# Performance work log

Hardware: AMD Instinct MI355X
Metric: run time of the kernel (lower is better)

The kernel has to match this reference:

```python
import math
import jax, jax.numpy as jnp
from jax import lax


D_MODEL = 2048
BATCH = 2
SEQ = 16384
DEPTH = 2
DEC_BATCH = 16
DEC_SEQ = 32
PAST_LEN = 2048

CHUNK = 64
N_A_LAYERS = DEPTH // 2
N_B_LAYERS = DEPTH - N_A_LAYERS
SSM_GROUP = 16
N_GROUPS = D_MODEL // SSM_GROUP
SSM_STATE = 64
SCAN_BLOCK = CHUNK
N_HEADS = 8
HEAD_DIM = D_MODEL // (2 * N_HEADS)
V_DIM = 2 * HEAD_DIM
ROT_DIM = HEAD_DIM // 4
ROPE_THETA = 500000.0
Q_BLOCK = 128
D_FF = 5632
CONV_W = 3
PLE_DIM = 256
EPS = 1e-6
SUBLN_EPS = 1e-5


def _rmsnorm(x, g, eps=EPS):
    xf = x.astype(jnp.float32)
    y = xf * lax.rsqrt(jnp.mean(xf * xf, axis=-1, keepdims=True) + eps)
    return (y * g.astype(jnp.float32)).astype(x.dtype)


def _rope_partial(x, pos):
    half = ROT_DIM // 2
    inv = ROPE_THETA ** (-jnp.arange(half, dtype=jnp.float32) * 2.0 / ROT_DIM)
    ang = pos.astype(jnp.float32)[:, None] * inv[None, :]
    cos = jnp.cos(ang)[None, :, None, None, :]
    sin = jnp.sin(ang)[None, :, None, None, :]
    xf = x.astype(jnp.float32)
    x1 = xf[..., :half]
    x2 = xf[..., half:ROT_DIM]
    out = jnp.concatenate([x1 * cos - x2 * sin, x2 * cos + x1 * sin, xf[..., ROT_DIM:]], axis=-1)
    return out.astype(x.dtype)


def _s5_scan(u, s_re, s_im, a_re, a_im, log_dt, b_re, b_im, c_re, c_im, d_skip):
    f32 = jnp.float32
    bt, L, _ = u.shape
    uf = u.astype(f32).reshape(bt, L, N_GROUPS, SSM_GROUP)
    a_re = a_re.astype(f32)
    a_im = a_im.astype(f32)
    dt = jnp.exp(log_dt.astype(f32))[:, None]
    mag = jnp.exp(a_re * dt)
    lb_re = mag * jnp.cos(a_im * dt)
    lb_im = mag * jnp.sin(a_im * dt)
    den = a_re * a_re + a_im * a_im
    n_re = lb_re - 1.0
    k_re = (n_re * a_re + lb_im * a_im) / den
    k_im = (lb_im * a_re - n_re * a_im) / den
    b_re = b_re.astype(f32)
    b_im = b_im.astype(f32)
    bb_re = k_re[..., None] * b_re - k_im[..., None] * b_im
    bb_im = k_re[..., None] * b_im + k_im[..., None] * b_re
    c_re = c_re.astype(f32)
    c_im = c_im.astype(f32)
    blk = SCAN_BLOCK if L % SCAN_BLOCK == 0 else L
    nb = L // blk
    ub = uf.reshape(bt, nb, blk, N_GROUPS, SSM_GROUP).swapaxes(0, 1)
    a_blk_re = jnp.broadcast_to(lb_re, (bt, blk, N_GROUPS, SSM_STATE))
    a_blk_im = jnp.broadcast_to(lb_im, (bt, blk, N_GROUPS, SSM_STATE))

    def combine(e1, e2):
        a1r, a1i, b1r, b1i = e1
        a2r, a2i, b2r, b2i = e2
        return (a2r * a1r - a2i * a1i,
                a2r * a1i + a2i * a1r,
                a2r * b1r - a2i * b1i + b2r,
                a2r * b1i + a2i * b1r + b2i)

    def step(carry, ut):
        xr0, xi0 = carry
        bu_re = jnp.einsum('blgc,gpc->blgp', ut, bb_re)
        bu_im = jnp.einsum('blgc,gpc->blgp', ut, bb_im)
        pr, pi, sr, si = lax.associative_scan(combine, (a_blk_re, a_blk_im, bu_re, bu_im), axis=1)
        xr = sr + pr * xr0[:, None] - pi * xi0[:, None]
        xi = si + pr * xi0[:, None] + pi * xr0[:, None]
        y = jnp.einsum('blgp,gcp->blgc', xr, c_re) - jnp.einsum('blgp,gcp->blgc', xi, c_im)
        return (xr[:, -1], xi[:, -1]), y

    (fr, fi), ys = lax.scan(step, (s_re.astype(f32), s_im.astype(f32)), ub)
    y = ys.swapaxes(0, 1).reshape(bt, L, D_MODEL) + uf.reshape(bt, L, D_MODEL) * d_skip.astype(f32)
    return y.astype(u.dtype), fr, fi


def _glu(y, w_glu):
    g = jax.nn.gelu(y)
    z = g @ w_glu
    return z[..., :D_MODEL] * jax.nn.sigmoid(z[..., D_MODEL:])


def _conv_ffn(h, conv0, g, w_up, conv_w, conv_b, w_down):
    L = h.shape[1]
    z = _rmsnorm(h, g) @ w_up
    zp = jnp.concatenate([conv0.astype(z.dtype), z], axis=1)
    c = conv_b
    for k in range(CONV_W):
        c = c + conv_w[k] * zp[:, k:k + L]
    out = (jax.nn.silu(c[..., D_FF:]) * c[..., :D_FF]) @ w_down
    return out, zp[:, -(CONV_W - 1):]


def _ple(h, p_i, g, w_gate, w_proj):
    return h + (p_i @ w_proj) * jax.nn.sigmoid(_rmsnorm(h, g) @ w_gate)


def _shared_kv(h, pos, g, w_k, w_v):
    bt, L, _ = h.shape
    n = _rmsnorm(h, g)
    k = _rope_partial((n @ w_k).reshape(bt, L, N_HEADS, 2, HEAD_DIM), pos)
    v = (n @ w_v).reshape(bt, L, N_HEADS, V_DIM)
    return k, v


def _diff_attend(q, k, v, q_cid, k_cid, lam):
    f32 = jnp.float32
    scale = HEAD_DIM ** -0.5
    kf = k.astype(f32)
    vf = v.astype(f32)

    def block(args):
        qb, cb = args
        s = jnp.einsum('bqhcd,bkhcd->bhcqk', qb.astype(f32), kf) * scale
        mask = k_cid[None, :] <= cb[:, None]
        s = jnp.where(mask, s, -jnp.inf)
        pr = jax.nn.softmax(s, axis=-1)
        a = pr[:, :, 0] - lam * pr[:, :, 1]
        return jnp.einsum('bhqk,bkhv->bqhv', a, vf)

    bq, sq = q.shape[:2]
    if sq > Q_BLOCK and sq % Q_BLOCK == 0:
        nb = sq // Q_BLOCK
        qb = q.reshape(bq, nb, Q_BLOCK, N_HEADS, 2, HEAD_DIM).swapaxes(0, 1)
        cb = q_cid.reshape(nb, Q_BLOCK)
        o = lax.map(block, (qb, cb))
        return o.swapaxes(0, 1).reshape(bq, sq, N_HEADS, V_DIM)
    return block((q, q_cid))


def _diff_attn(u, pos, k_all, v_all, layer_idx, w_q, lq1, lk1, lq2, lk2, g_sub, w_o):
    bt, L, _ = u.shape
    f32 = jnp.float32
    q = _rope_partial((u @ w_q).reshape(bt, L, N_HEADS, 2, HEAD_DIM), pos)
    lam_init = 0.8 - 0.6 * math.exp(-0.3 * layer_idx)
    lam = (jnp.exp(jnp.sum(lq1.astype(f32) * lk1.astype(f32)))
           - jnp.exp(jnp.sum(lq2.astype(f32) * lk2.astype(f32))) + lam_init)
    k_cid = jnp.arange(k_all.shape[1], dtype=jnp.int32) // CHUNK
    o = _diff_attend(q, k_all, v_all, pos // CHUNK, k_cid, lam)
    o = _rmsnorm(o, g_sub, SUBLN_EPS) * (1.0 - lam_init)
    return o.reshape(bt, L, N_HEADS * V_DIM).astype(u.dtype) @ w_o


def _run_group(x, p, pos0, ssm_re0, ssm_im0, conv0, k_cache, v_cache, W):
    bt, L, _ = x.shape
    pos = pos0 + jnp.arange(L, dtype=jnp.int32)
    h = x
    ssm_re, ssm_im, conv_new = [], [], []
    k_rows = v_rows = k_all = v_all = None
    for i in range(DEPTH):
        u = _rmsnorm(h, W['norm_mix'][i])
        if i < N_A_LAYERS:
            y, sr, si = _s5_scan(u, ssm_re0[i], ssm_im0[i], W['ssm_a_re'][i], W['ssm_a_im'][i],
                                 W['ssm_log_dt'][i], W['ssm_b_re'][i], W['ssm_b_im'][i],
                                 W['ssm_c_re'][i], W['ssm_c_im'][i], W['ssm_d'][i])
            ssm_re.append(sr)
            ssm_im.append(si)
            h = h + _glu(y, W['w_glu'][i])
        else:
            if i == N_A_LAYERS:
                k_rows, v_rows = _shared_kv(h, pos, W['norm_kv'], W['w_k'], W['w_v'])
                if k_cache is None:
                    k_all, v_all = k_rows, v_rows
                else:
                    kc = k_cache.reshape(bt, k_cache.shape[1], N_HEADS, 2, HEAD_DIM).astype(k_rows.dtype)
                    k_all = jnp.concatenate([kc, k_rows], axis=1)
                    v_all = jnp.concatenate([v_cache.astype(v_rows.dtype), v_rows], axis=1)
            j = i - N_A_LAYERS
            h = h + _diff_attn(u, pos, k_all, v_all, i, W['w_q'][j], W['lambda_q1'][j],
                               W['lambda_k1'][j], W['lambda_q2'][j], W['lambda_k2'][j],
                               W['norm_sub'][j], W['w_o'][j])
        f, cs = _conv_ffn(h, conv0[i], W['norm_ffn'][i], W['w_up'][i], W['conv_w'][i],
                          W['conv_b'][i], W['w_down'][i])
        conv_new.append(cs)
        h = h + f
        h = _ple(h, p[i], W['norm_ple'][i], W['w_ple_gate'][i], W['w_ple_proj'][i])
    y = _rmsnorm(h, W['norm_final'])
    k_out = k_rows.reshape(bt, L, N_HEADS, 2 * HEAD_DIM)
    return y, jnp.stack(ssm_re), jnp.stack(ssm_im), jnp.stack(conv_new), k_out, v_rows


def setup_inputs(seed: int = 0) -> dict:
    key = jax.random.key(seed)
    ks = iter(jax.random.split(key, 48))
    f32 = jnp.float32

    def nrm(shape, scale=1.0):
        return jax.random.normal(next(ks), shape, f32) * scale

    def gain(shape):
        return 1.0 + nrm(shape, 0.02)

    qk = N_HEADS * 2 * HEAD_DIM
    vd = N_HEADS * V_DIM
    n_idx = jnp.arange(SSM_STATE, dtype=f32)
    return {
        'x_prompt': nrm((BATCH, SEQ, D_MODEL)),
        'x_sample': nrm((DEC_BATCH, DEC_SEQ, D_MODEL)),
        'state_ssm_re': nrm((N_A_LAYERS, DEC_BATCH, N_GROUPS, SSM_STATE), 0.5),
        'state_ssm_im': nrm((N_A_LAYERS, DEC_BATCH, N_GROUPS, SSM_STATE), 0.5),
        'state_conv': nrm((DEPTH, DEC_BATCH, CONV_W - 1, 2 * D_FF)),
        'cache_k': nrm((DEC_BATCH, PAST_LEN, N_HEADS, 2 * HEAD_DIM)),
        'cache_v': nrm((DEC_BATCH, PAST_LEN, N_HEADS, V_DIM)),
        'p_prompt': nrm((DEPTH, BATCH, SEQ, PLE_DIM)),
        'p_sample': nrm((DEPTH, DEC_BATCH, DEC_SEQ, PLE_DIM)),
        'norm_mix': gain((DEPTH, D_MODEL)),
        'ssm_a_re': -0.5 * jnp.exp(nrm((N_A_LAYERS, N_GROUPS, SSM_STATE), 0.02)),
        'ssm_a_im': math.pi * n_idx + nrm((N_A_LAYERS, N_GROUPS, SSM_STATE), 0.01),
        'ssm_log_dt': jax.random.uniform(next(ks), (N_A_LAYERS, N_GROUPS), f32,
                                         math.log(1e-3), math.log(1e-1)),
        'ssm_b_re': nrm((N_A_LAYERS, N_GROUPS, SSM_STATE, SSM_GROUP), (2 * SSM_GROUP) ** -0.5),
        'ssm_b_im': nrm((N_A_LAYERS, N_GROUPS, SSM_STATE, SSM_GROUP), (2 * SSM_GROUP) ** -0.5),
        'ssm_c_re': nrm((N_A_LAYERS, N_GROUPS, SSM_GROUP, SSM_STATE), SSM_STATE ** -0.5),
        'ssm_c_im': nrm((N_A_LAYERS, N_GROUPS, SSM_GROUP, SSM_STATE), SSM_STATE ** -0.5),
        'ssm_d': nrm((N_A_LAYERS, D_MODEL)),
        'w_glu': nrm((N_A_LAYERS, D_MODEL, 2 * D_MODEL), D_MODEL ** -0.5),
        'norm_kv': gain((D_MODEL,)),
        'w_k': nrm((D_MODEL, qk), D_MODEL ** -0.5),
        'w_v': nrm((D_MODEL, vd), D_MODEL ** -0.5),
        'w_q': nrm((N_B_LAYERS, D_MODEL, qk), D_MODEL ** -0.5),
        'lambda_q1': nrm((N_B_LAYERS, HEAD_DIM), 0.1),
        'lambda_k1': nrm((N_B_LAYERS, HEAD_DIM), 0.1),
        'lambda_q2': nrm((N_B_LAYERS, HEAD_DIM), 0.1),
        'lambda_k2': nrm((N_B_LAYERS, HEAD_DIM), 0.1),
        'norm_sub': gain((N_B_LAYERS, V_DIM)),
        'w_o': nrm((N_B_LAYERS, vd, D_MODEL), vd ** -0.5),
        'norm_ffn': gain((DEPTH, D_MODEL)),
        'w_up': nrm((DEPTH, D_MODEL, 2 * D_FF), D_MODEL ** -0.5),
# ... rest of the reference not shown
```

## Files before the change

kernel.hip:

```cpp
#include <hip/hip_runtime.h>
#include <cstdio>
#include <cstdint>

#ifndef MK_N_LAUNCHES
#define MK_N_LAUNCHES 1
#endif

#ifndef PROBE_ATT2
#define PROBE_ATT2 0
#endif
#ifndef PROBE_UP2
#define PROBE_UP2 0
#endif
#ifndef PROBE_G2
#define PROBE_G2 0
#endif
#ifndef PROBE_SSM2
#define PROBE_SSM2 0
#endif
#ifndef PROBE_MFMA
#define PROBE_MFMA 0
#endif
#ifndef PROBE_FF2
#define PROBE_FF2 0
// ... 572 lines not shown
            const unsigned tg = og / nx;
            if (og + 1u == (tg + 1u) * nx) xb_add(&bar[XB_TOPGEN], 1u);
            else XB_SPIN(xb_ld(&bar[XB_TOPGEN]) == tg, bar);
            __builtin_amdgcn_fence(__ATOMIC_ACQUIRE, "agent");
            xb_add(&bar[XB_XGEN(b.x)], 1u);
            asm volatile("s_waitcnt vmcnt(0)" ::: "memory");
        } else {
            XB_SPIN(xb_ld(&bar[XB_XGEN(b.x)]) == gen, bar);
            __builtin_amdgcn_fence(__ATOMIC_ACQUIRE, "agent");
            asm volatile("s_waitcnt vmcnt(0)" ::: "memory");
        }
    }
    __syncthreads();
}

namespace att {
constexpr float SCALE = 0.08838834764831845f, THR = 8.f;
constexpr int NW = 8, QBLK = 32, KVBLK = 64, QB = NW * QBLK, D = 128;
constexpr int SHM_V = KVBLK * D * 2, SHM_K = KVBLK * D * 2;
constexpr int LDS_ATT = 2 * SHM_V + 2 * SHM_K + NW * 64 * 4;
constexpr int QS = DM, KS = DM, OS = 2 * DM;
template <class A, class Bt> struct same_t { static constexpr bool v = false; };
template <class A> struct same_t<A, A> { static constexpr bool v = true; };
#define KSWZ(row, colB) ((row) * 256 + ((colB) ^ (((row) & 7) << 4)))
#define SBAR() __builtin_amdgcn_sched_barrier(0)
__device__ __forceinline__ int v_st(int k, int c) { const int kk = (k & ~0xC) | ((k & 4) << 1) | ((k & 8) >> 1); return ((kk >> 3) * 4 + (c >> 5)) * 512 + ((kk & 7) * 32 + (c & 31)) * 2; }
__device__ __forceinline__ int v_rd_base(int lane) { return ((lane & 3) << 3) | (((lane >> 2) & 3) << 6) | (((lane >> 4) & 1) << 5) | (((lane >> 5) & 1) << 8); }
constexpr int v_rd_off(int d0, int ks, int half) { return d0 * 512 + ks * 4096 + half * 2048; }
__device__ __forceinline__ int crow(int r, int hi) { return (r & 3) + 8 * (r >> 2) + 4 * hi; }
__device__ __forceinline__ unsigned cvtpk(float lo, float hi) { unsigned r; asm volatile("v_cvt_pk_bf16_f32 %0, %1, %2" : "=v"(r) : "v"(lo), "v"(hi)); return r; }
__device__ __forceinline__ bf16x8 pack8(f32x4 a, f32x4 b) { u32x4 w = {cvtpk(a[0], a[1]), cvtpk(a[2], a[3]), cvtpk(b[0], b[1]), cvtpk(b[2], b[3])}; return *reinterpret_cast<bf16x8*>(&w); }
template <class T> __device__ __forceinline__ bf16x8 load8(const T* p) {
    if constexpr (same_t<T, float>::v) { return pack8(*(const f32x4*)p, *(const f32x4*)(p + 4)); }
    else { return *reinterpret_cast<const bf16x8*>(p); }
}
__device__ __forceinline__ void partialSM(f32x16& p0, f32x16& p1, float& m_reg, float& mn, float& alpha) {
    float pmax;
    asm("v_max3_f32 %0, %1, %2, %3" : "=v"(pmax) : "v"(p0[0]), "v"(p0[1]), "v"(p0[2]));
#pragma unroll
    for (int r = 3; r < 15; r += 2) asm("v_max3_f32 %0, %0, %1, %2" : "+v"(pmax) : "v"(p0[r]), "v"(p0[r + 1]));
    asm("v_max3_f32 %0, %0, %1, %2" : "+v"(pmax) : "v"(p0[15]), "v"(p1[0]));
#pragma unroll
    for (int r = 1; r < 15; r += 2) asm("v_max3_f32 %0, %0, %1, %2" : "+v"(pmax) : "v"(p1[r]), "v"(p1[r + 1]));
    asm("v_max_f32 %0, %0, %1" : "+v"(pmax) : "v"(p1[15]));
    { auto rr = __builtin_amdgcn_permlane32_swap(__float_as_uint(pmax), __float_as_uint(pmax), false, false);
      asm("v_max_f32 %0, %1, %2" : "=v"(pmax) : "v"(__uint_as_float(rr[0])), "v"(__uint_as_float(rr[1]))); }
    constexpr float C2 = 1.4426950408889634f * SCALE;
    if (__builtin_expect(__all((pmax - m_reg) * SCALE <= THR), 1)) { mn = m_reg; alpha = 1.f; }
    else { mn = fmaxf(m_reg, pmax); alpha = __builtin_amdgcn_exp2f((m_reg - mn) * C2); m_reg = mn; }
    const float mnL = -mn * C2;
    for (int r = 0; r < 16; ++r) p0[r] = fmaf(p0[r], C2, mnL); for (int r = 0; r < 16; ++r) p1[r] = fmaf(p1[r], C2, mnL);
    for (int r = 0; r < 16; ++r) p0[r] = __builtin_amdgcn_exp2f(p0[r]);
}
__device__ __forceinline__ void partialSM2(f32x16& p0, f32x16& p1, float& mnL, float& mthr, float& alpha) {
    float pmax;
    asm("v_max3_f32 %0, %1, %2, %3" : "=v"(pmax) : "v"(p0[0]), "v"(p0[1]), "v"(p0[2]));
#pragma unroll
    for (int r = 3; r < 15; r += 2) asm("v_max3_f32 %0, %0, %1, %2" : "+v"(pmax) : "v"(p0[r]), "v"(p0[r + 1]));
    asm("v_max3_f32 %0, %0, %1, %2" : "+v"(pmax) : "v"(p0[15]), "v"(p1[0]));
#pragma unroll
    for (int r = 1; r < 15; r += 2) asm("v_max3_f32 %0, %0, %1, %2" : "+v"(pmax) : "v"(p1[r]), "v"(p1[r + 1]));
    asm("v_max_f32 %0, %0, %1" : "+v"(pmax) : "v"(p1[15]));
    { auto rr = __builtin_amdgcn_permlane32_swap(__float_as_uint(pmax), __float_as_uint(pmax), false, false);
      asm("v_max_f32 %0, %1, %2" : "=v"(pmax) : "v"(__uint_as_float(rr[0])), "v"(__uint_as_float(rr[1]))); }
    constexpr float C2 = 1.4426950408889634f * SCALE;
    if (__builtin_expect(__all(pmax <= mthr), 1)) { alpha = 1.f; }
    else { const float m_old = mnL * (-1.f / C2), mn = fmaxf(m_old, pmax); alpha = __builtin_amdgcn_exp2f((m_old - mn) * C2); mnL = -mn * C2; mthr = mn + THR / SCALE; }
    for (int r = 0; r < 16; ++r) p0[r] = fmaf(p0[r], C2, mnL); for (int r = 0; r < 16; ++r) p1[r] = fmaf(p1[r], C2, mnL);
    for (int r = 0; r < 16; ++r) p0[r] = __builtin_amdgcn_exp2f(p0[r]);
}
__device__ __forceinline__ void finishSM(f32x16& p0, f32x16& p1, float alpha, float& l_reg, bf16x8& pa0, bf16x8& pa1, bf16x8& pa2, bf16x8& pa3) {
    for (int r = 0; r < 16; ++r) p1[r] = __builtin_amdgcn_exp2f(p1[r]);
    float ps = 0; for (int r = 0; r < 16; ++r) ps += p0[r]; for (int r = 0; r < 16; ++r) ps += p1[r];
    { auto rr = __builtin_amdgcn_permlane32_swap(__float_as_uint(ps), __float_as_uint(ps), false, false);
      ps = __uint_as_float(rr[0]) + __uint_as_float(rr[1]); }
    l_reg = l_reg * alpha + ps;
#define PK4(P, B_, OUT) do { unsigned a0 = cvtpk(P[B_+0], P[B_+1]), a1 = cvtpk(P[B_+2], P[B_+3]);                          \
        unsigned b0 = cvtpk(P[B_+4], P[B_+5]), b1 = cvtpk(P[B_+6], P[B_+7]);                                             \
        auto r0 = __builtin_amdgcn_permlane32_swap(a0, b0, false, false); auto r1 = __builtin_amdgcn_permlane32_swap(a1, b1, false, false); \
        u32x4 w = {r0[0], r1[0], r0[1], r1[1]}; OUT = *reinterpret_cast<bf16x8*>(&w); } while (0)
    PK4(p0, 0, pa0); PK4(p0, 8, pa1); PK4(p1, 0, pa2); PK4(p1, 8, pa3);
#undef PK4
}
template <int KB>
__device__ __forceinline__ void qkt(f32x16& p0, f32x16& p1, const char* K_lds, int r32, int hi, const bf16x8* qr) {
    p0 = f32x16{}; p1 = f32x16{};
    const char* kb[4];
#pragma unroll
    for (int dd = 0; dd < 4; ++dd) kb[dd] = K_lds + KB * SHM_K + KSWZ(r32, (dd * 16 + hi * 8) * 2);
#pragma unroll
    for (int d0 = 0; d0 < 8; ++d0) { const char* a = kb[d0 & 3] + (d0 >> 2) * 128;
        bf16x8 b0 = *reinterpret_cast<const bf16x8*>(a);
        bf16x8 b1 = *reinterpret_cast<const bf16x8*>(a + 32 * 256);
        p0 = __builtin_amdgcn_mfma_f32_32x32x16_bf16(b0, qr[d0], p0, 0, 0, 0);
        p1 = __builtin_amdgcn_mfma_f32_32x32x16_bf16(b1, qr[d0], p1, 0, 0, 0); }
}
template <int VB>
__device__ __forceinline__ void pv_tile(f32x16* o, int vb0, bf16x8 pa0, bf16x8 pa1, bf16x8 pa2, bf16x8 pa3) {
#define TRRD(dst, off) asm volatile("ds_read_b64_tr_b16 %0, %1 offset:%2" : "=&v"(dst) : "v"(vb0), "i"(off) : "memory")
#define PV_D0(d0) do { s16x4 l0, l1, l2, l3, h0, h1, h2, h3; constexpr int b_ = VB * SHM_V + v_rd_off(d0, 0, 0); \
        TRRD(l0, b_); TRRD(h0, b_ + 2048); TRRD(l1, b_ + 4096); TRRD(h1, b_ + 6144); TRRD(l2, b_ + 8192); TRRD(h2, b_ + 10240); TRRD(l3, b_ + 12288); TRRD(h3, b_ + 14336); \
        asm volatile("s_waitcnt lgkmcnt(0)" ::: "memory"); SBAR();   \
        o[d0] = __builtin_amdgcn_mfma_f32_32x32x16_bf16(pa0, (bf16x8){l0[0], l0[1], l0[2], l0[3], h0[0], h0[1], h0[2], h0[3]}, o[d0], 0, 0, 0);   \
        o[d0] = __builtin_amdgcn_mfma_f32_32x32x16_bf16(pa1, (bf16x8){l1[0], l1[1], l1[2], l1[3], h1[0], h1[1], h1[2], h1[3]}, o[d0], 0, 0, 0);   \
        o[d0] = __builtin_amdgcn_mfma_f32_32x32x16_bf16(pa2, (bf16x8){l2[0], l2[1], l2[2], l2[3], h2[0], h2[1], h2[2], h2[3]}, o[d0], 0, 0, 0);   \
        o[d0] = __builtin_amdgcn_mfma_f32_32x32x16_bf16(pa3, (bf16x8){l3[0], l3[1], l3[2], l3[3], h3[0], h3[1], h3[2], h3[3]}, o[d0], 0, 0, 0); } while (0)
    PV_D0(0); PV_D0(1); PV_D0(2); PV_D0(3);
#undef PV_D0
#undef TRRD
}

template <class TIn> struct BlockRef { const TIn* Q; const TIn* K; const TIn* V; const TIn* Kt; const TIn* Vt; bf16_t* O; int P0, nt, nrows, pad; };
template <class TIn> struct Seam {
    bf16x8 qr[8];
    bf16x8 st_v0, st_v1, st_k0, st_k1; f32x4 sf0, sf1, sf2, sf3;
    f32x4 tq[16];
};
template <bool SMP, class TIn> __device__ __forceinline__ const TIn* kvrow(const TIn* p, const TIn* pt, int k0, int rr, int sc) {
    if (SMP && k0 >= PAST) return pt + (unsigned)((rr < DSEQ ? rr : DSEQ - 1) * KS + sc);
    return p + (unsigned)((k0 + rr) * KS + sc);
}
#define VMW() asm volatile("s_waitcnt vmcnt(0)" ::: "memory")
// ... 68 lines not shown
#pragma unroll
        for (int d0 = 0; d0 < 8; ++d0) S.qr[d0] = load8<TIn>(nxt.Q + (unsigned)((wid * QBLK + r32) * QS + d0 * 16 + hi * 8)); }
    SBAR();
    finishSM(pA0, pA1, alA, l_reg, pa0, pa1, pa2, pa3); SBAR();
    if constexpr (F32) {
#pragma unroll
        for (int e = 8; e < 16; ++e) S.tq[e] = *(const f32x4*)QROW(e); SBAR(); }
#undef QROW
    pv_tile<0>(o, vb0, pa0, pa1, pa2, pa3);
    if (even) { MASKT(pB0, pB1, NT - 1); partialSM(pB0, pB1, m_reg, mnB, alB); __syncthreads(); RESC(alB);
        finishSM(pB0, pB1, alB, l_reg, pa0, pa1, pa2, pa3); SBAR(); pv_tile<1>(o, vb0, pa0, pa1, pa2, pa3); }
    SBAR(); SEAM_K0();
    if (hi == 0) li_l[r32] = l_reg; asm volatile("s_waitcnt lgkmcnt(0)" ::: "memory");
    float rli[16];
#pragma unroll
    for (int r = 0; r < 16; ++r) rli[r] = __builtin_amdgcn_rcpf(li_l[crow(r, hi)]);
    bf16_t* Ow = cur.O;
    const bool st_ok = wid * QBLK < cur.nrows;
#pragma unroll
    for (int r = 0; r < 16; ++r) { const int orow = crow(r, hi);
#pragma unroll
        for (int d0 = 0; d0 < 4; ++d0) { const float v = o[d0][r] * rli[r];
            const float vn = __shfl_xor(v, 1);
            if (st_ok && (r32 & 1) == 0) *(unsigned*)(Ow + (unsigned)((wid * QBLK + orow) * OS + d0 * 32 + r32)) = cvtpk(v, vn); } }
    if constexpr (F32) {
#pragma unroll
        for (int d0 = 0; d0 < 8; ++d0) S.qr[d0] = pack8(S.tq[2 * d0], S.tq[2 * d0 + 1]); }
    __syncthreads();
#undef RESC
#undef KBASE
#undef MASKT
#undef SEAM_K0
#undef HALF_STEP
}
#undef VMW
#undef VMWN
#undef SLOAD_H
#undef SWRITE_HK
#undef SWRITE_HV
#undef SWRITE_H
#undef SLOAD_F
#undef SWRITE_KF
#undef SWRITE_VF
}

namespace datt {
using att::crow; using att::cvtpk; using att::partialSM; using att::finishSM;
constexpr int SHM_V = 64 * 256 * 2, SHM_K = 64 * 128 * 2, L_V = 0, L_K = 2 * SHM_V, L_WS = 2 * SHM_V + 2 * SHM_K;
constexpr int QS = DM, KS = DM, OS = 2 * DM;
__device__ __forceinline__ int v_st2(int k, int c) { const int kk = (k & ~0xC) | ((k & 4) << 1) | ((k & 8) >> 1); return ((kk >> 3) * 8 + (c >> 5)) * 512 + ((kk & 7) * 32 + (c & 31)) * 2; }
struct DRef { const bf16_t* Q; const bf16_t* K; const bf16_t* V; bf16_t* O; int P0, pad; };
struct DSeam { bf16x8 qr[8]; };
template <int KB>
__device__ __forceinline__ void qkt(f32x16& p0, f32x16& p1, const LAS char* const* kb, const bf16x8* qr) {
    p0 = f32x16{}; p1 = f32x16{};
#define KRD(set, d0) do { const LAS char* a_ = kb[(d0) & 3] + (KB * SHM_K + ((d0) >> 2) * 128); set[0] = *reinterpret_cast<const LAS bf16x8*>(a_); set[1] = *reinterpret_cast<const LAS bf16x8*>(a_ + 32 * 256); } while (0)
#define KMM(set, d0) do { p0 = __builtin_amdgcn_mfma_f32_32x32x16_bf16(set[0], qr[d0], p0, 0, 0, 0); p1 = __builtin_amdgcn_mfma_f32_32x32x16_bf16(set[1], qr[d0], p1, 0, 0, 0); } while (0)
    bf16x8 ka[2], kc[2];
    KRD(ka, 0); KRD(kc, 1); SBAR();
    KMM(ka, 0); SBAR(); KRD(ka, 2); SBAR();
    KMM(kc, 1); SBAR(); KRD(kc, 3); SBAR();
    KMM(ka, 2); SBAR(); KRD(ka, 4); SBAR();
    KMM(kc, 3); SBAR(); KRD(kc, 5); SBAR();
    KMM(ka, 4); SBAR(); KRD(ka, 6); SBAR();
    KMM(kc, 5); SBAR(); KRD(kc, 7); SBAR();
    KMM(ka, 6); SBAR();
    KMM(kc, 7); SBAR();
#undef KRD
#undef KMM
}
template <int VB>
__device__ __forceinline__ void pv_tile(f32x16* o, int vb0, bf16x8 pa0, bf16x8 pa1, bf16x8 pa2, bf16x8 pa3) {
#define TRRD(dst, off) asm volatile("ds_read_b64_tr_b16 %0, %1 offset:%2" : "=&v"(dst) : "v"(vb0), "i"(off) : "memory")
#define PV_RD(S_, d0) do { constexpr int b_ = VB * SHM_V + (d0) * 512; \
        TRRD(S_[0], b_); TRRD(S_[1], b_ + 4096); TRRD(S_[2], b_ + 8192); TRRD(S_[3], b_ + 12288); TRRD(S_[4], b_ + 16384); TRRD(S_[5], b_ + 20480); TRRD(S_[6], b_ + 24576); TRRD(S_[7], b_ + 28672); } while (0)
#define PV_MM(S_, d0) do { \
        o[d0] = __builtin_amdgcn_mfma_f32_32x32x16_bf16(pa0, (bf16x8){S_[0][0], S_[0][1], S_[0][2], S_[0][3], S_[1][0], S_[1][1], S_[1][2], S_[1][3]}, o[d0], 0, 0, 0);   \
        o[d0] = __builtin_amdgcn_mfma_f32_32x32x16_bf16(pa1, (bf16x8){S_[2][0], S_[2][1], S_[2][2], S_[2][3], S_[3][0], S_[3][1], S_[3][2], S_[3][3]}, o[d0], 0, 0, 0);   \
        o[d0] = __builtin_amdgcn_mfma_f32_32x32x16_bf16(pa2, (bf16x8){S_[4][0], S_[4][1], S_[4][2], S_[4][3], S_[5][0], S_[5][1], S_[5][2], S_[5][3]}, o[d0], 0, 0, 0);   \
        o[d0] = __builtin_amdgcn_mfma_f32_32x32x16_bf16(pa3, (bf16x8){S_[6][0], S_[6][1], S_[6][2], S_[6][3], S_[7][0], S_[7][1], S_[7][2], S_[7][3]}, o[d0], 0, 0, 0); } while (0)
#define PV_W8() do { asm volatile("s_waitcnt lgkmcnt(8)" ::: "memory"); SBAR(); } while (0)
#define PV_W0() do { asm volatile("s_waitcnt lgkmcnt(0)" ::: "memory"); SBAR(); } while (0)
    s16x4 sa[8], sb[8];
    PV_RD(sa, 0); PV_RD(sb, 1); PV_W8(); PV_MM(sa, 0); SBAR();
    PV_RD(sa, 2); PV_W8(); PV_MM(sb, 1); SBAR();
    PV_RD(sb, 3); PV_W8(); PV_MM(sa, 2); SBAR();
    PV_RD(sa, 4); PV_W8(); PV_MM(sb, 3); SBAR();
    PV_RD(sb, 5); PV_W8(); PV_MM(sa, 4); SBAR();
    PV_RD(sa, 6); PV_W8(); PV_MM(sb, 5); SBAR();
    PV_RD(sb, 7); PV_W8(); PV_MM(sa, 6); SBAR();
    PV_W0(); PV_MM(sb, 7); SBAR();
#undef PV_RD
#undef PV_MM
#undef PV_W8
#undef PV_W0
#undef TRRD
}
#define DVMW() asm volatile("s_waitcnt vmcnt(0)" ::: "memory")
#define DLOADQ(R_) do { _Pragma("unroll") for (int d0_ = 0; d0_ < 8; ++d0_) S.qr[d0_] = *(const bf16x8*)((R_).Q + (unsigned)((wid * 32 + r32) * QS + d0_ * 16 + hi * 8)); } while (0)
#define DDMA(R_, k0, bf) do { \
        const __amdgpu_buffer_rsrc_t rk_ = __builtin_amdgcn_make_buffer_rsrc((void*)(R_).K, 0, 0x7ffffff0, 0x00020000), rv_ = __builtin_amdgcn_make_buffer_rsrc((void*)(R_).V, 0, 0x7ffffff0, 0x00020000); \
        _Pragma("unroll") for (int j_ = 0; j_ < 2; ++j_) __builtin_amdgcn_raw_ptr_buffer_load_lds(rk_, (LAS unsigned*)(lds + L_K + (bf) * SHM_K + (8 * j_ + wid) * 1024), 16, (int)(offK * 2u), (int)(((k0) + 32 * j_) * KS * 2), 0, 0); \
        _Pragma("unroll") for (int j_ = 0; j_ < 4; ++j_) __builtin_amdgcn_raw_ptr_buffer_load_lds(rv_, (LAS unsigned*)(lds + L_V + (bf) * SHM_V + (8 * j_ + wid) * 1024), 16, (int)(offV * 2u), (int)(((k0) + 16 * j_) * KS * 2), 0, 0); } while (0)
__device__ __forceinline__ void dattn_prime(const DRef& cur, LAS char* lds, DSeam& S) {
    const int tid = threadIdx.x, wid = __builtin_amdgcn_readfirstlane(tid >> 6), lane = tid & 63, r32 = lane & 31, hi = lane >> 5;
    const int rowK = 4 * wid + (lane >> 4); const unsigned offK = (unsigned)(rowK * KS + (((lane & 15) ^ (rowK & 7)) * 8));
    const int sub = 2 * wid + (lane >> 5), kk = (sub >> 3) * 8 + ((lane & 31) >> 2), kv = (kk & ~0xC) | ((kk & 4) << 1) | ((kk & 8) >> 1); const unsigned offV = (unsigned)(kv * KS + (sub & 7) * 32 + (lane & 3) * 8);
    DLOADQ(cur); DDMA(cur, 0, 0); DVMW();
    __syncthreads();
}
__device__ __forceinline__ void dattn_block(const DRef& cur, const DRef& nxt, LAS char* lds, DSeam& S) {
    const int tid = threadIdx.x, wid = __builtin_amdgcn_readfirstlane(tid >> 6), lane = tid & 63, r32 = lane & 31, hi = lane >> 5;
    const int NT = (cur.P0 + 255) / 64 + 1;
    const int qlo = cur.P0 + wid * 32;
    const LAS char* kbase[4];
#pragma unroll
    for (int dd = 0; dd < 4; ++dd) { int a_ = (int)(uintptr_t)(lds + L_K) + KSWZ(r32, (dd * 16 + hi * 8) * 2); asm volatile("" : "+v"(a_)); kbase[dd] = (const LAS char*)(uintptr_t)a_; }
    float* ws = (float*)(lds + L_WS) + wid * 64; float* li_l = ws, * al_l = ws + 32;
    float mnL_reg = 1e30f * (1.4426950408889634f * att::SCALE), mthr_reg = -1e30f, l_reg = 0; f32x16 o[8] = {};
    const int rowK = 4 * wid + (lane >> 4); const unsigned offK = (unsigned)(rowK * KS + (((lane & 15) ^ (rowK & 7)) * 8));
    const int sub = 2 * wid + (lane >> 5), kk = (sub >> 3) * 8 + ((lane & 31) >> 2), kv = (kk & ~0xC) | ((kk & 4) << 1) | ((kk & 8) >> 1); const unsigned offV = (unsigned)(kv * KS + (sub & 7) * 32 + (lane & 3) * 8);
    const int vb0 = (int)(uintptr_t)(lds + L_V) + att::v_rd_base(lane);
    f32x16 p0, p1; float mn, al; bf16x8 pa0, pa1, pa2, pa3;
    if (wid >= 4) __builtin_amdgcn_s_setprio(1);
#define DSTEP(t, B, NB) do { \
        if ((t) + 1 < NT) DDMA(cur, ((t) + 1) * 64, NB); else DDMA(nxt, 0, NB); \
        SBAR(); qkt<B>(p0, p1, kbase, S.qr); SBAR(); \
        if ((t) + 1 == NT) DLOADQ(nxt); \
        if (__builtin_expect((t) * 64 > (qlo & ~63), 0)) { asm volatile("" ::: "memory"); const float NEG_ = -__builtin_inff(); _Pragma("unroll") for (int r_ = 0; r_ < 16; ++r_) { p0[r_] = NEG_; p1[r_] = NEG_; } asm volatile("" : "+v"(p0), "+v"(p1)); } \
        att::partialSM2(p0, p1, mnL_reg, mthr_reg, al); finishSM(p0, p1, al, l_reg, pa0, pa1, pa2, pa3); SBAR(); \
        if (__any(al < 1.f)) { if (hi == 0) al_l[r32] = al; asm volatile("s_waitcnt lgkmcnt(0)" ::: "memory"); \
            _Pragma("unroll") for (int d_ = 0; d_ < 8; ++d_) _Pragma("unroll") for (int r = 0; r < 16; ++r) o[d_][r] *= al_l[crow(r, hi)]; } \
        pv_tile<B>(o, vb0, pa0, pa1, pa2, pa3); SBAR(); \
        DVMW(); __syncthreads(); } while (0)
    for (int t = 0; t < NT; t += 2) { DSTEP(t, 0, 1); DSTEP(t + 1, 1, 0); }
#undef DSTEP
    __builtin_amdgcn_s_setprio(0);
    if (hi == 0) li_l[r32] = l_reg; asm volatile("s_waitcnt lgkmcnt(0)" ::: "memory");
    float rli[16];
#pragma unroll
    for (int r = 0; r < 16; ++r) rli[r] = __builtin_amdgcn_rcpf(li_l[crow(r, hi)]);
#pragma unroll
    for (int r = 0; r < 16; ++r) { const int orow = crow(r, hi);
#pragma unroll
        for (int d0 = 0; d0 < 8; ++d0) { const float v = o[d0][r] * rli[r];
            const float vn = __shfl_xor(v, 1);
            if ((r32 & 1) == 0) *(unsigned*)(cur.O + (unsigned)((wid * 32 + orow) * OS + d0 * 32 + r32)) = cvtpk(v, vn); } }
}
#undef DVMW
#undef DLOADQ
#undef DDMA
}

struct Args { const float* in[38]; float* out; unsigned char* ws; int ph_lo, ph_hi; };
typedef const float* cfp_t;
typedef const __attribute__((address_space(4))) unsigned char* KP;
__device__ __forceinline__ KP kargs() { KP p = (KP)__builtin_amdgcn_kernarg_segment_ptr(); asm volatile("" : "+s"(p)); return p; }
struct Frame {
    LAS unsigned char* lds; KP kp;
    int tid, lane, wave, G, bid;
    __device__ __forceinline__ const float* in(int i) const { return *(const __attribute__((address_space(4))) cfp_t*)(kp + 8 * i); }
    __device__ __forceinline__ float* out() const { return *(float* const __attribute__((address_space(4)))*)(kp + 304); }
    __device__ __forceinline__ unsigned char* ws() const { return *(unsigned char* const __attribute__((address_space(4)))*)(kp + 312); }
};
static_assert(sizeof(Args) == 328, "Args layout");
enum { I_XP = 0, I_XS, I_SRE, I_SIM, I_SCONV, I_CK, I_CV, I_PP, I_PS, I_NMIX, I_ARE, I_AIM, I_LDT, I_BRE, I_BIM, I_CRE, I_CIM, I_SSMD, I_WGLU, I_NKV, I_WK, I_WV, I_WQ,
       I_LQ1, I_LK1, I_LQ2, I_LK2, I_NSUB, I_WO, I_NFFN, I_WUP, I_CONVW, I_CONVB, I_WDOWN, I_NPLE, I_WGATE, I_WPROJ, I_NFIN };

__device__ __forceinline__ void transpose_item(const float* W, int K, int N, bf16_t* WT, int row_off, const float* gain, int pairhalf, LAS float* scr, int item, int lane) {
    const int nblk = N / 32, kb = item / nblk, nb = item % nblk, k0 = 64 * kb, n0 = 32 * nb;
    int c0 = n0; if (pairhalf) c0 = ((n0 >> 7) & 1) * pairhalf + (n0 >> 8) * 128 + (n0 & 127);
#pragma unroll 8
    for (int i = 0; i < 32; ++i) { const int kk = 2 * i + (lane >> 5); float v = W[(size_t)(k0 + kk) * N + c0 + (lane & 31)]; if (gain) v *= gain[k0 + kk]; scr[kk * 33 + (lane & 31)] = v; }
    asm volatile("s_waitcnt lgkmcnt(0)" ::: "memory");
    const int c = lane & 7;
#pragma unroll
    for (int j = 0; j < 4; ++j) { const int n = (lane >> 3) + 8 * j; const LAS float* s = scr + (8 * c) * 33 + n;
        u32x4 o; o.x = cvt_pk_bf16(s[0 * 33], s[1 * 33]); o.y = cvt_pk_bf16(s[2 * 33], s[3 * 33]); o.z = cvt_pk_bf16(s[4 * 33], s[5 * 33]); o.w = cvt_pk_bf16(s[6 * 33], s[7 * 33]);
        *(u32x4*)(WT + (size_t)(row_off + n0 + n) * K + k0 + 8 * c) = o; }
    asm volatile("s_waitcnt lgkmcnt(0)" ::: "memory");
}

__device__ __forceinline__ void ssm_build_group(Frame& F, int g) {
    LAS f32x2* lbp = (LAS f32x2*)F.lds;
    LAS f32x2* Bb = lbp + 17 * 64;
    LAS f32x2* Cc = Bb + 64 * 16;
    LAS float* Kd = (LAS float*)(Cc + 16 * 64);
    LAS float* Dd = Kd + 4096;
    LAS f32x2* kt = (LAS f32x2*)(Dd + 16);
    const float* are = F.in(I_ARE) + g * 64; const float* aim = F.in(I_AIM) + g * 64;
    const int tid = F.tid;
    for (int i = tid; i < 17 * 64; i += NTHR) { const int d = i >> 6, p = i & 63; const double dt = exp((double)F.in(I_LDT)[g]); const double ar = are[p], ai = aim[p];
        const double mag = exp(ar * dt * d); double sn, cs; sincos(ai * dt * d, &sn, &cs); lbp[d * 64 + p] = (f32x2){(float)(mag * cs), (float)(mag * sn)}; }
    if (tid < 64) {
        const int p = tid; const double dt = exp((double)F.in(I_LDT)[g]); const double ar = are[p], ai = aim[p];
        const double mag = exp(ar * dt); double sn, cs; sincos(ai * dt, &sn, &cs); const double lr = mag * cs, li = mag * sn, den = ar * ar + ai * ai, nr = lr - 1.0;
        kt[p] = (f32x2){(float)((nr * ar + li * ai) / den), (float)((li * ar - nr * ai) / den)};
    }
    if (tid < 16) Dd[tid] = F.in(I_SSMD)[g * 16 + tid];
    __syncthreads();
// ... 442 lines not shown
```

Baseline: 10.40 ms.

## Transpose PV MFMA so query rows map to lanes in decode-attention

Swaps the MFMA operand order in the decode differential-attention PV step so the output accumulator is transposed, with each lane owning one query row. This lets the per-row softmax rescale use the lane's own alpha instead of a round trip through LDS. The epilogue also uses the lane's own l value and writes 16-byte vector stores via permlane32_swap instead of shuffles plus 4-byte stores. The K-read address setup moves into qkt, which drops the asm barrier that pinned the addresses in registers; this risks extra address arithmetic or different register allocation.

```diff
diff --git a/kernel.hip b/kernel.hip
--- a/kernel.hip
+++ b/kernel.hip
@@ -838,9 +838,12 @@
 struct DRef { const bf16_t* Q; const bf16_t* K; const bf16_t* V; bf16_t* O; int P0, pad; };
 struct DSeam { bf16x8 qr[8]; };
 template <int KB>
-__device__ __forceinline__ void qkt(f32x16& p0, f32x16& p1, const LAS char* const* kb, const bf16x8* qr) {
+__device__ __forceinline__ void qkt(f32x16& p0, f32x16& p1, const char* K_lds, int r32, int hi, const bf16x8* qr) {
     p0 = f32x16{}; p1 = f32x16{};
-#define KRD(set, d0) do { const LAS char* a_ = kb[(d0) & 3] + (KB * SHM_K + ((d0) >> 2) * 128); set[0] = *reinterpret_cast<const LAS bf16x8*>(a_); set[1] = *reinterpret_cast<const LAS bf16x8*>(a_ + 32 * 256); } while (0)
+    const char* kb[4];
+#pragma unroll
+    for (int dd = 0; dd < 4; ++dd) kb[dd] = K_lds + KB * SHM_K + KSWZ(r32, (dd * 16 + hi * 8) * 2);
+#define KRD(set, d0) do { const char* a_ = kb[(d0) & 3] + ((d0) >> 2) * 128; set[0] = *reinterpret_cast<const bf16x8*>(a_); set[1] = *reinterpret_cast<const bf16x8*>(a_ + 32 * 256); } while (0)
 #define KMM(set, d0) do { p0 = __builtin_amdgcn_mfma_f32_32x32x16_bf16(set[0], qr[d0], p0, 0, 0, 0); p1 = __builtin_amdgcn_mfma_f32_32x32x16_bf16(set[1], qr[d0], p1, 0, 0, 0); } while (0)
     bf16x8 ka[2], kc[2];
     KRD(ka, 0); KRD(kc, 1); SBAR();
@@ -861,10 +864,10 @@
 #define PV_RD(S_, d0) do { constexpr int b_ = VB * SHM_V + (d0) * 512; \
         TRRD(S_[0], b_); TRRD(S_[1], b_ + 4096); TRRD(S_[2], b_ + 8192); TRRD(S_[3], b_ + 12288); TRRD(S_[4], b_ + 16384); TRRD(S_[5], b_ + 20480); TRRD(S_[6], b_ + 24576); TRRD(S_[7], b_ + 28672); } while (0)
 #define PV_MM(S_, d0) do { \
-        o[d0] = __builtin_amdgcn_mfma_f32_32x32x16_bf16(pa0, (bf16x8){S_[0][0], S_[0][1], S_[0][2], S_[0][3], S_[1][0], S_[1][1], S_[1][2], S_[1][3]}, o[d0], 0, 0, 0);   \
-        o[d0] = __builtin_amdgcn_mfma_f32_32x32x16_bf16(pa1, (bf16x8){S_[2][0], S_[2][1], S_[2][2], S_[2][3], S_[3][0], S_[3][1], S_[3][2], S_[3][3]}, o[d0], 0, 0, 0);   \
-        o[d0] = __builtin_amdgcn_mfma_f32_32x32x16_bf16(pa2, (bf16x8){S_[4][0], S_[4][1], S_[4][2], S_[4][3], S_[5][0], S_[5][1], S_[5][2], S_[5][3]}, o[d0], 0, 0, 0);   \
-        o[d0] = __builtin_amdgcn_mfma_f32_32x32x16_bf16(pa3, (bf16x8){S_[6][0], S_[6][1], S_[6][2], S_[6][3], S_[7][0], S_[7][1], S_[7][2], S_[7][3]}, o[d0], 0, 0, 0); } while (0)
+        o[d0] = __builtin_amdgcn_mfma_f32_32x32x16_bf16((bf16x8){S_[0][0], S_[0][1], S_[0][2], S_[0][3], S_[1][0], S_[1][1], S_[1][2], S_[1][3]}, pa0, o[d0], 0, 0, 0);   \
+        o[d0] = __builtin_amdgcn_mfma_f32_32x32x16_bf16((bf16x8){S_[2][0], S_[2][1], S_[2][2], S_[2][3], S_[3][0], S_[3][1], S_[3][2], S_[3][3]}, pa1, o[d0], 0, 0, 0);   \
+        o[d0] = __builtin_amdgcn_mfma_f32_32x32x16_bf16((bf16x8){S_[4][0], S_[4][1], S_[4][2], S_[4][3], S_[5][0], S_[5][1], S_[5][2], S_[5][3]}, pa2, o[d0], 0, 0, 0);   \
+        o[d0] = __builtin_amdgcn_mfma_f32_32x32x16_bf16((bf16x8){S_[6][0], S_[6][1], S_[6][2], S_[6][3], S_[7][0], S_[7][1], S_[7][2], S_[7][3]}, pa3, o[d0], 0, 0, 0); } while (0)
 #define PV_W8() do { asm volatile("s_waitcnt lgkmcnt(8)" ::: "memory"); SBAR(); } while (0)
 #define PV_W0() do { asm volatile("s_waitcnt lgkmcnt(0)" ::: "memory"); SBAR(); } while (0)
     s16x4 sa[8], sb[8];
@@ -899,9 +902,7 @@
     const int tid = threadIdx.x, wid = __builtin_amdgcn_readfirstlane(tid >> 6), lane = tid & 63, r32 = lane & 31, hi = lane >> 5;
     const int NT = (cur.P0 + 255) / 64 + 1;
     const int qlo = cur.P0 + wid * 32;
-    const LAS char* kbase[4];
-#pragma unroll
-    for (int dd = 0; dd < 4; ++dd) { int a_ = (int)(uintptr_t)(lds + L_K) + KSWZ(r32, (dd * 16 + hi * 8) * 2); asm volatile("" : "+v"(a_)); kbase[dd] = (const LAS char*)(uintptr_t)a_; }
+    const char* K_lds = (const char*)(lds + L_K);
     float* ws = (float*)(lds + L_WS) + wid * 64; float* li_l = ws, * al_l = ws + 32;
     float mnL_reg = 1e30f * (1.4426950408889634f * att::SCALE), mthr_reg = -1e30f, l_reg = 0; f32x16 o[8] = {};
     const int rowK = 4 * wid + (lane >> 4); const unsigned offK = (unsigned)(rowK * KS + (((lane & 15) ^ (rowK & 7)) * 8));
@@ -911,27 +912,28 @@
     if (wid >= 4) __builtin_amdgcn_s_setprio(1);
 #define DSTEP(t, B, NB) do { \
         if ((t) + 1 < NT) DDMA(cur, ((t) + 1) * 64, NB); else DDMA(nxt, 0, NB); \
-        SBAR(); qkt<B>(p0, p1, kbase, S.qr); SBAR(); \
+        SBAR(); qkt<B>(p0, p1, K_lds, r32, hi, S.qr); SBAR(); \
         if ((t) + 1 == NT) DLOADQ(nxt); \
         if (__builtin_expect((t) * 64 > (qlo & ~63), 0)) { asm volatile("" ::: "memory"); const float NEG_ = -__builtin_inff(); _Pragma("unroll") for (int r_ = 0; r_ < 16; ++r_) { p0[r_] = NEG_; p1[r_] = NEG_; } asm volatile("" : "+v"(p0), "+v"(p1)); } \
         att::partialSM2(p0, p1, mnL_reg, mthr_reg, al); finishSM(p0, p1, al, l_reg, pa0, pa1, pa2, pa3); SBAR(); \
-        if (__any(al < 1.f)) { if (hi == 0) al_l[r32] = al; asm volatile("s_waitcnt lgkmcnt(0)" ::: "memory"); \
-            _Pragma("unroll") for (int d_ = 0; d_ < 8; ++d_) _Pragma("unroll") for (int r = 0; r < 16; ++r) o[d_][r] *= al_l[crow(r, hi)]; } \
+        if (__any(al < 1.f)) { \
+            _Pragma("unroll") for (int d_ = 0; d_ < 8; ++d_) _Pragma("unroll") for (int r = 0; r < 16; ++r) o[d_][r] *= al; } \
         pv_tile<B>(o, vb0, pa0, pa1, pa2, pa3); SBAR(); \
         DVMW(); __syncthreads(); } while (0)
     for (int t = 0; t < NT; t += 2) { DSTEP(t, 0, 1); DSTEP(t + 1, 1, 0); }
 #undef DSTEP
     __builtin_amdgcn_s_setprio(0);
-    if (hi == 0) li_l[r32] = l_reg; asm volatile("s_waitcnt lgkmcnt(0)" ::: "memory");
-    float rli[16];
-#pragma unroll
-    for (int r = 0; r < 16; ++r) rli[r] = __builtin_amdgcn_rcpf(li_l[crow(r, hi)]);
-#pragma unroll
-    for (int r = 0; r < 16; ++r) { const int orow = crow(r, hi);
-#pragma unroll
-        for (int d0 = 0; d0 < 8; ++d0) { const float v = o[d0][r] * rli[r];
-            const float vn = __shfl_xor(v, 1);
-            if ((r32 & 1) == 0) *(unsigned*)(cur.O + (unsigned)((wid * 32 + orow) * OS + d0 * 32 + r32)) = cvtpk(v, vn); } }
+    const float rl = __builtin_amdgcn_rcpf(l_reg);
+    bf16_t* const obase = cur.O + (unsigned)((wid * 32 + r32) * OS + 8 * hi);
+#pragma unroll
+    for (int d0 = 0; d0 < 8; ++d0)
+#pragma unroll
+        for (int gp = 0; gp < 2; ++gp) {
+            const unsigned a0 = cvtpk(o[d0][8 * gp + 0] * rl, o[d0][8 * gp + 1] * rl), a1 = cvtpk(o[d0][8 * gp + 2] * rl, o[d0][8 * gp + 3] * rl);
+            const unsigned b0 = cvtpk(o[d0][8 * gp + 4] * rl, o[d0][8 * gp + 5] * rl), b1 = cvtpk(o[d0][8 * gp + 6] * rl, o[d0][8 * gp + 7] * rl);
+            auto s0 = __builtin_amdgcn_permlane32_swap(a0, b0, false, false); auto s1 = __builtin_amdgcn_permlane32_swap(a1, b1, false, false);
+            u32x4 w = {s0[0], s1[0], s0[1], s1[1]};
+            *(u32x4*)(obase + d0 * 32 + 16 * gp) = w; }
 }
 #undef DVMW
 #undef DLOADQ
```

Result: no change. 10.38 ms (median of 2 runs) (-0.2%).

## Interleave softmax exponentials with PV MFMAs in decode attention

Applied to the files above, without the earlier changes.

The decode attention block now computes only the first 8 exponentials before the PV stage. The remaining 24 exp2, the row-sum reduction and the bf16 packing are spread across a new fine-grained PV loop, so transcendental work overlaps the MFMA and LDS transpose reads. K-tile address computation moves into qkt, using generic pointers instead of precomputed LAS-qualified bases. This increases scheduling barriers and could raise register pressure. The generic-pointer change may also cost address-space inference.

```diff
diff --git a/kernel.hip b/kernel.hip
--- a/kernel.hip
+++ b/kernel.hip
@@ -648,7 +648,7 @@
     for (int r = 0; r < 16; ++r) p0[r] = fmaf(p0[r], C2, mnL); for (int r = 0; r < 16; ++r) p1[r] = fmaf(p1[r], C2, mnL);
     for (int r = 0; r < 16; ++r) p0[r] = __builtin_amdgcn_exp2f(p0[r]);
 }
-__device__ __forceinline__ void partialSM2(f32x16& p0, f32x16& p1, float& mnL, float& mthr, float& alpha) {
+template <int NEXP = 16> __device__ __forceinline__ void partialSM2(f32x16& p0, f32x16& p1, float& mnL, float& mthr, float& alpha) {
     float pmax;
     asm("v_max3_f32 %0, %1, %2, %3" : "=v"(pmax) : "v"(p0[0]), "v"(p0[1]), "v"(p0[2]));
 #pragma unroll
@@ -663,7 +663,7 @@
     if (__builtin_expect(__all(pmax <= mthr), 1)) { alpha = 1.f; }
     else { const float m_old = mnL * (-1.f / C2), mn = fmaxf(m_old, pmax); alpha = __builtin_amdgcn_exp2f((m_old - mn) * C2); mnL = -mn * C2; mthr = mn + THR / SCALE; }
     for (int r = 0; r < 16; ++r) p0[r] = fmaf(p0[r], C2, mnL); for (int r = 0; r < 16; ++r) p1[r] = fmaf(p1[r], C2, mnL);
-    for (int r = 0; r < 16; ++r) p0[r] = __builtin_amdgcn_exp2f(p0[r]);
+    for (int r = 0; r < NEXP; ++r) p0[r] = __builtin_amdgcn_exp2f(p0[r]);
 }
 __device__ __forceinline__ void finishSM(f32x16& p0, f32x16& p1, float alpha, float& l_reg, bf16x8& pa0, bf16x8& pa1, bf16x8& pa2, bf16x8& pa3) {
     for (int r = 0; r < 16; ++r) p1[r] = __builtin_amdgcn_exp2f(p1[r]);
@@ -838,9 +838,12 @@
 struct DRef { const bf16_t* Q; const bf16_t* K; const bf16_t* V; bf16_t* O; int P0, pad; };
 struct DSeam { bf16x8 qr[8]; };
 template <int KB>
-__device__ __forceinline__ void qkt(f32x16& p0, f32x16& p1, const LAS char* const* kb, const bf16x8* qr) {
+__device__ __forceinline__ void qkt(f32x16& p0, f32x16& p1, const char* K_lds, int r32, int hi, const bf16x8* qr) {
     p0 = f32x16{}; p1 = f32x16{};
-#define KRD(set, d0) do { const LAS char* a_ = kb[(d0) & 3] + (KB * SHM_K + ((d0) >> 2) * 128); set[0] = *reinterpret_cast<const LAS bf16x8*>(a_); set[1] = *reinterpret_cast<const LAS bf16x8*>(a_ + 32 * 256); } while (0)
+    const char* kb[4];
+#pragma unroll
+    for (int dd = 0; dd < 4; ++dd) kb[dd] = K_lds + KB * SHM_K + KSWZ(r32, (dd * 16 + hi * 8) * 2);
+#define KRD(set, d0) do { const char* a_ = kb[(d0) & 3] + ((d0) >> 2) * 128; set[0] = *reinterpret_cast<const bf16x8*>(a_); set[1] = *reinterpret_cast<const bf16x8*>(a_ + 32 * 256); } while (0)
 #define KMM(set, d0) do { p0 = __builtin_amdgcn_mfma_f32_32x32x16_bf16(set[0], qr[d0], p0, 0, 0, 0); p1 = __builtin_amdgcn_mfma_f32_32x32x16_bf16(set[1], qr[d0], p1, 0, 0, 0); } while (0)
     bf16x8 ka[2], kc[2];
     KRD(ka, 0); KRD(kc, 1); SBAR();
@@ -854,6 +857,64 @@
     KMM(kc, 7); SBAR();
 #undef KRD
 #undef KMM
+}
+template <int B_> __device__ __forceinline__ bf16x8 pk4(const f32x16& P) {
+    const unsigned a0 = cvtpk(P[B_ + 0], P[B_ + 1]), a1 = cvtpk(P[B_ + 2], P[B_ + 3]), b0 = cvtpk(P[B_ + 4], P[B_ + 5]), b1 = cvtpk(P[B_ + 6], P[B_ + 7]);
+    auto r0 = __builtin_amdgcn_permlane32_swap(a0, b0, false, false); auto r1 = __builtin_amdgcn_permlane32_swap(a1, b1, false, false);
+    u32x4 w = {r0[0], r1[0], r0[1], r1[1]}; return *reinterpret_cast<bf16x8*>(&w);
+}
+__device__ __forceinline__ void smA(const f32x16& p0, float& ps, bf16x8& pa0) {
+    ps = 0.f;
+#pragma unroll
+    for (int r = 0; r < 8; ++r) ps += p0[r];
+    pa0 = pk4<0>(p0);
+}
+template <int VB>
+__device__ __forceinline__ void pv_tile2(f32x16* o, int vb0, bf16x8 pa0, f32x16& p0, f32x16& p1, float& ps, float alpha, float& l_reg) {
+#define TRRD(dst, off) asm volatile("ds_read_b64_tr_b16 %0, %1 offset:%2" : "=&v"(dst) : "v"(vb0), "i"(off) : "memory")
+#define PV_RD(S_, g, d0) do { constexpr int b_ = VB * SHM_V + (d0) * 512 + (g) * 8192; TRRD(S_[0], b_); TRRD(S_[1], b_ + 4096); } while (0)
+#define PV_MM1(S_, d0, PA) do { o[d0] = __builtin_amdgcn_mfma_f32_32x32x16_bf16(PA, (bf16x8){S_[0][0], S_[0][1], S_[0][2], S_[0][3], S_[1][0], S_[1][1], S_[1][2], S_[1][3]}, o[d0], 0, 0, 0); } while (0)
+#define PV_SL(P, r) do { P[r] = __builtin_amdgcn_exp2f(P[r]); ps += P[r]; } while (0)
+#define PV_W(n) do { asm volatile("s_waitcnt lgkmcnt(" #n ")" ::: "memory"); SBAR(); } while (0)
+    s16x4 s0[2], s1[2], s2[2]; bf16x8 pa1, pa2, pa3;
+    PV_RD(s0, 0, 0); PV_RD(s1, 0, 1);
+    PV_RD(s2, 0, 2); PV_W(4); PV_MM1(s0, 0, pa0); PV_SL(p0, 8); SBAR();
+    PV_RD(s0, 0, 3); PV_W(4); PV_MM1(s1, 1, pa0); PV_SL(p0, 9); SBAR();
+    PV_RD(s1, 0, 4); PV_W(4); PV_MM1(s2, 2, pa0); PV_SL(p0, 10); SBAR();
+    PV_RD(s2, 0, 5); PV_W(4); PV_MM1(s0, 3, pa0); PV_SL(p0, 11); SBAR();
+    PV_RD(s0, 0, 6); PV_W(4); PV_MM1(s1, 4, pa0); PV_SL(p0, 12); SBAR();
+    PV_RD(s1, 0, 7); PV_W(4); PV_MM1(s2, 5, pa0); PV_SL(p0, 13); SBAR();
+    PV_RD(s2, 1, 0); PV_W(4); PV_MM1(s0, 6, pa0); PV_SL(p0, 14); SBAR();
+    PV_RD(s0, 1, 1); PV_W(4); PV_MM1(s1, 7, pa0); PV_SL(p0, 15); SBAR();
+    PV_RD(s1, 1, 2); PV_W(4); pa1 = pk4<8>(p0); PV_MM1(s2, 0, pa1); PV_SL(p1, 0); SBAR();
+    PV_RD(s2, 1, 3); PV_W(4); PV_MM1(s0, 1, pa1); PV_SL(p1, 1); SBAR();
+    PV_RD(s0, 1, 4); PV_W(4); PV_MM1(s1, 2, pa1); PV_SL(p1, 2); SBAR();
+    PV_RD(s1, 1, 5); PV_W(4); PV_MM1(s2, 3, pa1); PV_SL(p1, 3); SBAR();
+    PV_RD(s2, 1, 6); PV_W(4); PV_MM1(s0, 4, pa1); PV_SL(p1, 4); SBAR();
+    PV_RD(s0, 1, 7); PV_W(4); PV_MM1(s1, 5, pa1); PV_SL(p1, 5); SBAR();
+    PV_RD(s1, 2, 0); PV_W(4); PV_MM1(s2, 6, pa1); PV_SL(p1, 6); SBAR();
+    PV_RD(s2, 2, 1); PV_W(4); PV_MM1(s0, 7, pa1); PV_SL(p1, 7); SBAR();
+    PV_RD(s0, 2, 2); PV_W(4); pa2 = pk4<0>(p1); PV_MM1(s1, 0, pa2); PV_SL(p1, 8); SBAR();
+    PV_RD(s1, 2, 3); PV_W(4); PV_MM1(s2, 1, pa2); PV_SL(p1, 9); SBAR();
+    PV_RD(s2, 2, 4); PV_W(4); PV_MM1(s0, 2, pa2); PV_SL(p1, 10); SBAR();
+    PV_RD(s0, 2, 5); PV_W(4); PV_MM1(s1, 3, pa2); PV_SL(p1, 11); SBAR();
+    PV_RD(s1, 2, 6); PV_W(4); PV_MM1(s2, 4, pa2); PV_SL(p1, 12); SBAR();
+    PV_RD(s2, 2, 7); PV_W(4); PV_MM1(s0, 5, pa2); PV_SL(p1, 13); SBAR();
+    PV_RD(s0, 3, 0); PV_W(4); PV_MM1(s1, 6, pa2); PV_SL(p1, 14); SBAR();
+    PV_RD(s1, 3, 1); PV_W(4); PV_MM1(s2, 7, pa2); PV_SL(p1, 15); SBAR();
+    PV_RD(s2, 3, 2); PV_W(4); pa3 = pk4<8>(p1); PV_MM1(s0, 0, pa3); { auto rr = __builtin_amdgcn_permlane32_swap(__float_as_uint(ps), __float_as_uint(ps), false, false); ps = __uint_as_float(rr[0]) + __uint_as_float(rr[1]); l_reg = l_reg * alpha + ps; } SBAR();
+    PV_RD(s0, 3, 3); PV_W(4); PV_MM1(s1, 1, pa3); SBAR();
+    PV_RD(s1, 3, 4); PV_W(4); PV_MM1(s2, 2, pa3); SBAR();
+    PV_RD(s2, 3, 5); PV_W(4); PV_MM1(s0, 3, pa3); SBAR();
+    PV_RD(s0, 3, 6); PV_W(4); PV_MM1(s1, 4, pa3); SBAR();
+    PV_RD(s1, 3, 7); PV_W(4); PV_MM1(s2, 5, pa3); SBAR();
+    PV_W(2); PV_MM1(s0, 6, pa3); SBAR();
+    PV_W(0); PV_MM1(s1, 7, pa3); SBAR();
+#undef TRRD
+#undef PV_RD
+#undef PV_MM1
+#undef PV_SL
+#undef PV_W
 }
 template <int VB>
 __device__ __forceinline__ void pv_tile(f32x16* o, int vb0, bf16x8 pa0, bf16x8 pa1, bf16x8 pa2, bf16x8 pa3) {
@@ -899,25 +960,23 @@
     const int tid = threadIdx.x, wid = __builtin_amdgcn_readfirstlane(tid >> 6), lane = tid & 63, r32 = lane & 31, hi = lane >> 5;
     const int NT = (cur.P0 + 255) / 64 + 1;
     const int qlo = cur.P0 + wid * 32;
-    const LAS char* kbase[4];
-#pragma unroll
-    for (int dd = 0; dd < 4; ++dd) { int a_ = (int)(uintptr_t)(lds + L_K) + KSWZ(r32, (dd * 16 + hi * 8) * 2); asm volatile("" : "+v"(a_)); kbase[dd] = (const LAS char*)(uintptr_t)a_; }
+    const char* K_lds = (const char*)(lds + L_K);
     float* ws = (float*)(lds + L_WS) + wid * 64; float* li_l = ws, * al_l = ws + 32;
     float mnL_reg = 1e30f * (1.4426950408889634f * att::SCALE), mthr_reg = -1e30f, l_reg = 0; f32x16 o[8] = {};
     const int rowK = 4 * wid + (lane >> 4); const unsigned offK = (unsigned)(rowK * KS + (((lane & 15) ^ (rowK & 7)) * 8));
     const int sub = 2 * wid + (lane >> 5), kk = (sub >> 3) * 8 + ((lane & 31) >> 2), kv = (kk & ~0xC) | ((kk & 4) << 1) | ((kk & 8) >> 1); const unsigned offV = (unsigned)(kv * KS + (sub & 7) * 32 + (lane & 3) * 8);
     const int vb0 = (int)(uintptr_t)(lds + L_V) + att::v_rd_base(lane);
-    f32x16 p0, p1; float mn, al; bf16x8 pa0, pa1, pa2, pa3;
+    f32x16 p0, p1; float al, psum; bf16x8 pa0;
     if (wid >= 4) __builtin_amdgcn_s_setprio(1);
 #define DSTEP(t, B, NB) do { \
         if ((t) + 1 < NT) DDMA(cur, ((t) + 1) * 64, NB); else DDMA(nxt, 0, NB); \
-        SBAR(); qkt<B>(p0, p1, kbase, S.qr); SBAR(); \
+        SBAR(); qkt<B>(p0, p1, K_lds, r32, hi, S.qr); SBAR(); \
         if ((t) + 1 == NT) DLOADQ(nxt); \
         if (__builtin_expect((t) * 64 > (qlo & ~63), 0)) { asm volatile("" ::: "memory"); const float NEG_ = -__builtin_inff(); _Pragma("unroll") for (int r_ = 0; r_ < 16; ++r_) { p0[r_] = NEG_; p1[r_] = NEG_; } asm volatile("" : "+v"(p0), "+v"(p1)); } \
-        att::partialSM2(p0, p1, mnL_reg, mthr_reg, al); finishSM(p0, p1, al, l_reg, pa0, pa1, pa2, pa3); SBAR(); \
+        att::partialSM2<8>(p0, p1, mnL_reg, mthr_reg, al); smA(p0, psum, pa0); SBAR(); \
         if (__any(al < 1.f)) { if (hi == 0) al_l[r32] = al; asm volatile("s_waitcnt lgkmcnt(0)" ::: "memory"); \
             _Pragma("unroll") for (int d_ = 0; d_ < 8; ++d_) _Pragma("unroll") for (int r = 0; r < 16; ++r) o[d_][r] *= al_l[crow(r, hi)]; } \
-        pv_tile<B>(o, vb0, pa0, pa1, pa2, pa3); SBAR(); \
+        pv_tile2<B>(o, vb0, pa0, p0, p1, psum, al, l_reg); SBAR(); \
         DVMW(); __syncthreads(); } while (0)
     for (int t = 0; t < NT; t += 2) { DSTEP(t, 0, 1); DSTEP(t + 1, 1, 0); }
 #undef DSTEP
```

Result: no change. 10.33 ms (-0.8%).
